# Performance work log

Measured on AMD Instinct MI355X. Metric: run time of the kernel, lower is better.

The kernel has to match this reference:

```python
"""Hybrid diffusion / flow-matching backbone layer over latent tokens (Griffin-style parallel merge).

Inputs:  x (BATCH, SEQ, D_MODEL) noisy latent tokens on a GRID_W-wide grid,
         c (BATCH, D_MODEL) conditioning vector, ctx (BATCH, CTX_LEN, D_MODEL) context tokens,
         c_ctx (D_MODEL,) learned conditioning vector for context tokens, plus per-layer weights
         stacked along a leading DEPTH axis.
Output:  latent stream (BATCH, SEQ, D_MODEL).
Per layer: adaLN(SiLU(c)) -> pre-RMSNorm -> one combined input projection -> parallel branches
  [multi-head latent attention with 2-D axial rotary decoupled key + QK-norm]
  [bidirectional S5 diagonal complex SSM + GELU/GLU]
 -> per-channel sigmoid-gated sum -> output projection -> gated residual;
 then adaLN -> pre-RMSNorm -> gated MLP with centred depthwise conv -> gated residual.
Context tokens run through the same weights (modulated by c_ctx) and read only context tokens.
"""
import math
import jax, jax.numpy as jnp
from jax import lax

D_MODEL = 1024
BATCH = 4
SEQ = 8192
DEPTH = 1

CTX_LEN = 256
GRID_W = 64
N_HEADS = 8
QK_NOPE = 64
QK_ROPE = 32
QK_DIM = QK_NOPE + QK_ROPE
V_DIM = 64
Q_LORA = 384
KV_LORA = 256
ATTN_WIDTH = N_HEADS * V_DIM
ROPE_THETA = 10000.0
ROPE_AXIS_PAIRS = QK_ROPE // 4
Q_BLOCK = 128
SSM_WIDTH = 512
SSM_GROUP = 16
SSM_GROUPS = SSM_WIDTH // SSM_GROUP
SSM_STATE = 64
FFN_HIDDEN = 2816
CONV_W = 3
N_BRANCH = 2
EPS = 1e-6
IN_SPLITS = (Q_LORA, Q_LORA + KV_LORA, Q_LORA + KV_LORA + QK_ROPE,
             Q_LORA + KV_LORA + QK_ROPE + SSM_WIDTH)
IN_WIDTH = Q_LORA + KV_LORA + QK_ROPE + SSM_WIDTH + N_BRANCH * D_MODEL


def rmsnorm(x, g):
    xf = x.astype(jnp.float32)
    y = xf * lax.rsqrt(jnp.mean(xf * xf, axis=-1, keepdims=True) + EPS)
    return (y * g.astype(jnp.float32)).astype(x.dtype)


def modulate(h, shift, scale):
    return h * (1.0 + scale) + shift


def axial_rope(rows):
    row = jnp.repeat(jnp.arange(rows), GRID_W)
    col = jnp.tile(jnp.arange(GRID_W), rows)
    freqs = ROPE_THETA ** (-jnp.arange(ROPE_AXIS_PAIRS, dtype=jnp.float32) / ROPE_AXIS_PAIRS)
    ang = jnp.concatenate([row[:, None] * freqs, col[:, None] * freqs], axis=-1)
    return jnp.cos(ang), jnp.sin(ang)


def apply_rope(t, cos, sin):
    nope, rope = t[..., :QK_NOPE], t[..., QK_NOPE:]
    r1, r2 = jnp.split(rope, 2, axis=-1)
    cs = cos[:, None, :].astype(t.dtype)
    sn = sin[:, None, :].astype(t.dtype)
    return jnp.concatenate([nope, r1 * cs - r2 * sn, r1 * sn + r2 * cs], axis=-1)


def mla_q(cq, p, cos, sin):
    b, n = cq.shape[:2]
    q = (rmsnorm(cq, p["q_a_g"]) @ p["w_uq"]).reshape(b, n, N_HEADS, QK_DIM)
    q = rmsnorm(q, p["q_norm_g"])
    return q if cos is None else apply_rope(q, cos, sin)


def mla_kv(ckv, krope, p, cos, sin):
    b, n = ckv.shape[:2]
    kv = (rmsnorm(ckv, p["kv_a_g"]) @ p["w_ukv"]).reshape(b, n, N_HEADS, QK_NOPE + V_DIM)
    k_nope, v = jnp.split(kv, [QK_NOPE], axis=-1)
    k_pe = jnp.broadcast_to(krope[:, :, None, :], (b, n, N_HEADS, QK_ROPE))
    k = rmsnorm(jnp.concatenate([k_nope, k_pe], axis=-1), p["k_norm_g"])
    if cos is not None:
        k = apply_rope(k, cos, sin)
    return k, v


def attend(q, k, v):
    s = jnp.einsum("bqhd,bkhd->bhqk", q, k, preferred_element_type=jnp.float32) * (QK_DIM ** -0.5)
    w = jax.nn.softmax(s, axis=-1).astype(v.dtype)
    return jnp.einsum("bhqk,bkhd->bqhd", w, v)


def latent_attention(q, k_lat, v_lat, k_ctx, v_ctx):
    k = jnp.concatenate([k_lat, k_ctx], axis=1)
    v = jnp.concatenate([v_lat, v_ctx], axis=1)
    b, n = q.shape[:2]
    qb = q.reshape(b, n // Q_BLOCK, Q_BLOCK, N_HEADS, QK_DIM).swapaxes(0, 1)
    o = lax.map(lambda qi: attend(qi, k, v), qb)
    return o.swapaxes(0, 1).reshape(b, n, ATTN_WIDTH)


def _ssm_combine(e_i, e_j):
    a_i, b_i = e_i
    a_j, b_j = e_j
    return a_j * a_i, a_j * b_i + b_j


def s5_states(u, p, init_f, init_b):
    b, n = u.shape[:2]
    ug = u.astype(jnp.float32).reshape(b, n, SSM_GROUPS, SSM_GROUP)
    bmat = lax.complex(p["b_re"].astype(jnp.float32), p["b_im"].astype(jnp.float32))
    out = []
    for sfx, init, reverse in (("f", init_f, False), ("b", init_b, True)):
        lam = lax.complex(p["lam_re_" + sfx].astype(jnp.float32), p["lam_im_" + sfx].astype(jnp.float32))
        dt = jnp.exp(p["log_dt_" + sfx].astype(jnp.float32))[:, None]
        lam_bar = jnp.exp(lam * dt)
        b_bar = ((lam_bar - 1.0) / lam)[..., None] * bmat
        bu = jnp.einsum("gnc,bsgc->bsgn", b_bar, ug)
        if init is not None:
            edge = n - 1 if reverse else 0
            bu = bu.at[:, edge].add(lam_bar * init)
        a = jnp.broadcast_to(lam_bar, bu.shape)
        _, xs = lax.associative_scan(_ssm_combine, (a, bu), reverse=reverse, axis=1)
        out.append(xs)
    return out[0], out[1]


def s5_readout(u, xs_f, xs_b, p):
    b, n = u.shape[:2]
    y = u.astype(jnp.float32) * p["d_skip"].astype(jnp.float32)
    for sfx, xs in (("f", xs_f), ("b", xs_b)):
        cm = lax.complex(p["c_re_" + sfx].astype(jnp.float32), p["c_im_" + sfx].astype(jnp.float32))
        y = y + jnp.einsum("gcn,bsgn->bsgc", cm, xs).real.reshape(b, n, SSM_WIDTH)
    return y.astype(u.dtype)


def ssm_glu(y, w_glu):
    val, gate = jnp.split(jax.nn.gelu(y) @ w_glu, 2, axis=-1)
    return val * jax.nn.sigmoid(gate)


def merge_branches(a, s, gate_logits, w_out):
    ga, gs = jnp.split(gate_logits, N_BRANCH, axis=-1)
    return (jax.nn.sigmoid(ga) * a + jax.nn.sigmoid(gs) * s) @ w_out


def dwconv3(u, w, bias):
    up = jnp.pad(u, ((0, 0), (1, 1), (0, 0)))
    return up[:, :-2] * w[0] + up[:, 1:-1] * w[1] + up[:, 2:] * w[2] + bias


def conv_ffn(h, p):
    u = dwconv3(h @ p["w_up"], p["conv_w"], p["conv_b"])
    val, gate = jnp.split(u, 2, axis=-1)
    return (jax.nn.silu(gate) * val) @ p["w_down"]


def hybrid_layer(x, ctx, c, c_ctx, p, cos, sin, update_ctx):
    mod = jax.nn.silu(c) @ p["w_mod"] + p["b_mod"]
    mod_ctx = jax.nn.silu(c_ctx) @ p["w_mod"] + p["b_mod"]
    sh1, sc1, g1, sh2, sc2, g2 = jnp.split(mod[:, None, :], 6, axis=-1)
    csh1, csc1, cg1, csh2, csc2, cg2 = jnp.split(mod_ctx, 6, axis=-1)

    h = modulate(rmsnorm(x, p["norm1_g"]), sh1, sc1)
    hc = modulate(rmsnorm(ctx, p["norm1_g"]), csh1, csc1)
    cq, ckv, kr, u, gl = jnp.split(h @ p["w_in"], IN_SPLITS, axis=-1)
    ccq, cckv, ckr, cu, cgl = jnp.split(hc @ p["w_in"], IN_SPLITS, axis=-1)

    k_c, v_c = mla_kv(cckv, ckr, p, None, None)
    xs_cf, xs_cb = s5_states(cu, p, None, None)

    q_l = mla_q(cq, p, cos, sin)
    k_l, v_l = mla_kv(ckv, kr, p, cos, sin)
    a_l = latent_attention(q_l, k_l, v_l, k_c, v_c) @ p["w_o_attn"]
    xs_f, xs_b = s5_states(u, p, xs_cf[:, -1], xs_cb[:, 0])
    s_l = ssm_glu(s5_readout(u, xs_f, xs_b, p), p["w_glu"])
    x = x + g1 * merge_branches(a_l, s_l, gl, p["w_out"])

    if update_ctx:
        a_c = attend(mla_q(ccq, p, None, None), k_c, v_c).reshape(ctx.shape[0], ctx.shape[1], ATTN_WIDTH)
        s_c = ssm_glu(s5_readout(cu, xs_cf, xs_cb, p), p["w_glu"])
        ctx = ctx + cg1 * merge_branches(a_c @ p["w_o_attn"], s_c, cgl, p["w_out"])

    x = x + g2 * conv_ffn(modulate(rmsnorm(x, p["norm2_g"]), sh2, sc2), p)
    if update_ctx:
        ctx = ctx + cg2 * conv_ffn(modulate(rmsnorm(ctx, p["norm2_g"]), csh2, csc2), p)
    return x, ctx


def setup_inputs(seed: int = 0) -> dict:
    key = jax.random.key(seed)
    ks = iter(jax.random.split(key, 48))
    L, D, G, N, F = DEPTH, D_MODEL, SSM_GROUPS, SSM_STATE, FFN_HIDDEN

    def nrm(shape, scale):
        return jax.random.normal(next(ks), shape, jnp.float32) * scale

    def gain(n):
        return 1.0 + nrm((L, n), 0.02)

    n_idx = jnp.arange(N, dtype=jnp.float32)
    out = {}
    out["x"] = nrm((BATCH, SEQ, D), 1.0)
    out["c"] = nrm((BATCH, D), 1.0)
    out["ctx"] = nrm((BATCH, CTX_LEN, D), 1.0)
    out["c_ctx"] = nrm((D,), 1.0)
    out["w_mod"] = nrm((L, D, 6 * D), 0.5 * D ** -0.5)
    out["b_mod"] = nrm((L, 6 * D), 0.01)
    out["norm1_g"] = gain(D)
    out["norm2_g"] = gain(D)
    out["w_in"] = nrm((L, D, IN_WIDTH), D ** -0.5)
    out["q_a_g"] = gain(Q_LORA)
    out["w_uq"] = nrm((L, Q_LORA, N_HEADS * QK_DIM), Q_LORA ** -0.5)
    out["kv_a_g"] = gain(KV_LORA)
    out["w_ukv"] = nrm((L, KV_LORA, N_HEADS * (QK_NOPE + V_DIM)), KV_LORA ** -0.5)
    out["q_norm_g"] = gain(QK_DIM)
    out["k_norm_g"] = gain(QK_DIM)
    out["w_o_attn"] = nrm((L, ATTN_WIDTH, D), ATTN_WIDTH ** -0.5)
    for sfx in ("f", "b"):
        out["lam_re_" + sfx] = -0.5 + nrm((L, G, N), 0.01)
        out["lam_im_" + sfx] = math.pi * n_idx + nrm((L, G, N), 0.01)
        out["log_dt_" + sfx] = jax.random.uniform(next(ks), (L, G), jnp.float32,
                                                  math.log(1e-3), math.log(1e-1))
        out["c_re_" + sfx] = nrm((L, G, SSM_GROUP, N), (2.0 * N) ** -0.5)
        out["c_im_" + sfx] = nrm((L, G, SSM_GROUP, N), (2.0 * N) ** -0.5)
    out["b_re"] = nrm((L, G, N, SSM_GROUP), (2.0 * SSM_GROUP) ** -0.5)
    out["b_im"] = nrm((L, G, N, SSM_GROUP), (2.0 * SSM_GROUP) ** -0.5)
    out["d_skip"] = nrm((L, SSM_WIDTH), 1.0)
    out["w_glu"] = nrm((L, SSM_WIDTH, 2 * D), SSM_WIDTH ** -0.5)
    out["w_out"] = nrm((L, D, D), D ** -0.5)
    out["w_up"] = nrm((L, D, 2 * F), D ** -0.5)
    out["conv_w"] = nrm((L, CONV_W, 2 * F), CONV_W ** -0.5)
    out["conv_b"] = nrm((L, 2 * F), 0.01)
    out["w_down"] = nrm((L, F, D), F ** -0.5)
    return out


def reference(x, c, ctx, c_ctx, w_mod, b_mod, norm1_g, norm2_g, w_in, q_a_g, w_uq, kv_a_g, w_ukv,
              q_norm_g, k_norm_g, w_o_attn,
              lam_re_f, lam_im_f, log_dt_f, c_re_f, c_im_f,
              lam_re_b, lam_im_b, log_dt_b, c_re_b, c_im_b,
              b_re, b_im, d_skip, w_glu, w_out, w_up, conv_w, conv_b, w_down):
    rows = x.shape[1] // GRID_W
    cos, sin = axial_rope(rows)
    for l in range(DEPTH):
        p = dict(w_mod=w_mod[l], b_mod=b_mod[l], norm1_g=norm1_g[l], norm2_g=norm2_g[l], w_in=w_in[l],
                 q_a_g=q_a_g[l], w_uq=w_uq[l], kv_a_g=kv_a_g[l], w_ukv=w_ukv[l],
                 q_norm_g=q_norm_g[l], k_norm_g=k_norm_g[l], w_o_attn=w_o_attn[l],
                 lam_re_f=lam_re_f[l], lam_im_f=lam_im_f[l], log_dt_f=log_dt_f[l],
                 c_re_f=c_re_f[l], c_im_f=c_im_f[l],
                 lam_re_b=lam_re_b[l], lam_im_b=lam_im_b[l], log_dt_b=log_dt_b[l],
                 c_re_b=c_re_b[l], c_im_b=c_im_b[l],
                 b_re=b_re[l], b_im=b_im[l], d_skip=d_skip[l], w_glu=w_glu[l], w_out=w_out[l],
                 w_up=w_up[l], conv_w=conv_w[l], conv_b=conv_b[l], w_down=w_down[l])
        x, ctx = hybrid_layer(x, ctx, c, c_ctx, p, cos, sin, update_ctx=(l < DEPTH - 1))
    return x
```

## Files before the change

### kernel.hip

```cpp
#include <hip/hip_runtime.h>
#include <hip/hip_cooperative_groups.h>
#include <cstdio>
#include <cstdint>
#include <cmath>
namespace cg = cooperative_groups;

typedef unsigned short bf16_t;
typedef short bf16x8 __attribute__((ext_vector_type(8)));
typedef float f32x4 __attribute__((ext_vector_type(4)));
typedef unsigned u32x4 __attribute__((ext_vector_type(4)));
typedef unsigned u32x2 __attribute__((ext_vector_type(2)));
__device__ __forceinline__ float bf2f(bf16_t v) { return __uint_as_float(((unsigned)v) << 16); }
__device__ __forceinline__ bf16_t f2bf(float f) { unsigned u = __float_as_uint(f); return (bf16_t)((u + 0x7fffu + ((u >> 16) & 1u)) >> 16); }
__device__ __forceinline__ unsigned pk2(float lo, float hi) { unsigned r; asm volatile("v_cvt_pk_bf16_f32 %0, %1, %2" : "=v"(r) : "v"(lo), "v"(hi)); return r; }
__device__ __forceinline__ float lo16(unsigned w) { return __uint_as_float(w << 16); }
__device__ __forceinline__ float hi16(unsigned w) { return __uint_as_float(w & 0xffff0000u); }
__device__ __forceinline__ float sigmoidf_(float v) { return __builtin_amdgcn_rcpf(1.f + __builtin_amdgcn_exp2f(-1.4426950408889634f * v)); }
__device__ __forceinline__ float gelu_tanh(float v) { const float u = 0.7978845608028654f * (v + 0.044715f * v * v * v); return v * sigmoidf_(2.f * u); }
__device__ __forceinline__ float fq_sum(float v) {
  auto a = __builtin_amdgcn_permlane16_swap(__float_as_uint(v), __float_as_uint(v), false, false); v = __uint_as_float(a[0]) + __uint_as_float(a[1]);
  auto b = __builtin_amdgcn_permlane32_swap(__float_as_uint(v), __float_as_uint(v), false, false); return __uint_as_float(b[0]) + __uint_as_float(b[1]);
}
__device__ __forceinline__ float xor32(float v, bool lower) {
  auto b = __builtin_amdgcn_permlane32_swap(__float_as_uint(v), __float_as_uint(v), false, false); return lower ? __uint_as_float(b[1]) : __uint_as_float(b[0]);
// ... 10 lines not shown
constexpr int SKV = SEQ + CTX;
constexpr int KP = 128;
constexpr int CL = 32;
constexpr int NCHL = SEQ / CL, NCHC = CTX / CL;
constexpr int UA_ROWS = 1280, UA_K = 768;
constexpr float EPS = 1e-6f;
constexpr float QSCALE = 0.10206207261596577f * 1.4426950408889634f;
constexpr int WIN_N = 3328;

constexpr size_t MiB = 1u << 20;
constexpr size_t WS_MOD = 0;
constexpr size_t WS_AL = 256 * 1024;
constexpr size_t WS_RSQ = 384 * 1024, WS_RSK = WS_RSQ + 135168, WS_RSR = WS_RSK + 135168;
constexpr size_t WS_BAR = 832 * 1024;
constexpr size_t WS_LBOUND = 320 * 1024;
constexpr size_t WS_RS2 = 65 * MiB;
constexpr size_t WS_BIAS2 = 65 * MiB + 256 * 1024;
constexpr size_t WS_ROPE = 1 * MiB;
constexpr size_t WS_WIN = 2 * MiB;
constexpr size_t WS_WUQ = 9 * MiB;
constexpr size_t WS_WUKV = 10 * MiB;
constexpr size_t WS_WO = 11 * MiB;
constexpr size_t WS_WGLU = 12 * MiB;
constexpr size_t WS_WOUT = 14 * MiB;
constexpr size_t WS_WUP = 16 * MiB;
constexpr size_t WS_WDN = 27 * MiB;
constexpr size_t WS_WT = 33 * MiB;
constexpr size_t WS_W1 = 57 * MiB;
constexpr size_t WS_H = 66 * MiB;
constexpr size_t WS_MS = 66 * MiB;
constexpr size_t WS_H2 = 66 * MiB;
constexpr size_t WS_Y = 66 * MiB;
// ... 228 lines not shown
#pragma unroll
      for (int n = 0; n < 2; ++n) g[bj][n] = *(const f32x4*)(mod + b * 6144 + goff + col0 + bj * 128 + 4 * n);
    f32x4 bb[2][8];
#define RES_LOAD(ai, mh, d) do { _Pragma("unroll") for (int mm = 0; mm < 2; ++mm) _Pragma("unroll") for (int bj = 0; bj < 2; ++bj) _Pragma("unroll") for (int n = 0; n < 2; ++n) \
      d[(mm * 2 + bj) * 2 + n] = *(const f32x4*)(base + (size_t)(row0 + (ai) * 128 + ((mh) * 2 + mm) * 16) * 1024 + col0 + bj * 128 + 4 * n); } while (0)
#define RES_DO(ai, mh, d) do { _Pragma("unroll") for (int mm = 0; mm < 2; ++mm) _Pragma("unroll") for (int bj = 0; bj < 2; ++bj) _Pragma("unroll") for (int n = 0; n < 2; ++n) \
      *(f32x4*)(out + (size_t)(row0 + (ai) * 128 + ((mh) * 2 + mm) * 16) * 1024 + col0 + bj * 128 + 4 * n) = d[(mm * 2 + bj) * 2 + n] + g[bj][n] * acc[ai][bj][(mh) * 2 + mm][n]; } while (0)
    RES_LOAD(0, 0, bb[0]); RES_LOAD(0, 1, bb[1]); RES_DO(0, 0, bb[0]);
    RES_LOAD(1, 0, bb[0]); RES_DO(0, 1, bb[1]);
    RES_LOAD(1, 1, bb[1]); RES_DO(1, 0, bb[0]); RES_DO(1, 1, bb[1]);
#undef RES_LOAD
#undef RES_DO
  }
};


struct EpiRes2 {
  static constexpr bool PERM = true, AFTER_DRAIN = false;
  const float* base; const float* mod; const float* n2g; float* out; bf16_t* XB; float* RS2;
  __device__ __forceinline__ void operator()(const f32x4 (&acc)[2][2][4][2], const Unit& u, int wr, int wc, int fr, int fq) const {
    const int col0 = u.pn * 256 + wc * 32 + 8 * fq, row0 = u.pm * 256 + wr * 64 + fr, b = (u.pm * 256) / SEQ;
    f32x4 g[2][2], gg[2][2];
#pragma unroll
    for (int bj = 0; bj < 2; ++bj)
#pragma unroll
      for (int n = 0; n < 2; ++n) { const int c = col0 + bj * 128 + 4 * n; g[bj][n] = *(const f32x4*)(mod + b * 6144 + 2048 + c); gg[bj][n] = *(const f32x4*)(n2g + c) * (*(const f32x4*)(mod + b * 6144 + 4096 + c) + 1.f); }
    f32x4 bb[2][4];
#define RES_LOAD(k, d) do { _Pragma("unroll") for (int bj = 0; bj < 2; ++bj) _Pragma("unroll") for (int n = 0; n < 2; ++n) \
      d[bj * 2 + n] = *(const f32x4*)(base + (size_t)(row0 + ((k) >> 2) * 128 + ((k) & 3) * 16) * 1024 + col0 + bj * 128 + 4 * n); } while (0)
#define RES_DO(k, d) do { const size_t r_ = (size_t)(row0 + ((k) >> 2) * 128 + ((k) & 3) * 16); float ss = 0.f; \
      _Pragma("unroll") for (int bj = 0; bj < 2; ++bj) { const f32x4 v0 = d[bj * 2] + g[bj][0] * acc[(k) >> 2][bj][(k) & 3][0], v1 = d[bj * 2 + 1] + g[bj][1] * acc[(k) >> 2][bj][(k) & 3][1]; \
        *(f32x4*)(out + r_ * 1024 + col0 + bj * 128) = v0; *(f32x4*)(out + r_ * 1024 + col0 + bj * 128 + 4) = v1; \
        ss += (v0[0] * v0[0] + v0[1] * v0[1]) + (v0[2] * v0[2] + v0[3] * v0[3]) + (v1[0] * v1[0] + v1[1] * v1[1]) + (v1[2] * v1[2] + v1[3] * v1[3]); \
        *(u32x4*)(XB + r_ * 1024 + col0 + bj * 128) = pack8(v0 * gg[bj][0], v1 * gg[bj][1]); } \
      ss = fq_sum(ss); if (fq == 0) atomicAdd(RS2 + r_, ss); } while (0)
    RES_LOAD(0, bb[0]);
#pragma unroll
    for (int k = 0; k < 8; ++k) { if (k + 1 < 8) RES_LOAD(k + 1, bb[(k + 1) & 1]); RES_DO(k, bb[k & 1]); }
#undef RES_LOAD
#undef RES_DO
  }
};

template <int CTRL> __device__ __forceinline__ float dppf(float old, float src) {
  return __builtin_bit_cast(float, __builtin_amdgcn_update_dpp(__builtin_bit_cast(int, old), __builtin_bit_cast(int, src), CTRL, 0xf, 0xf, false));
}
struct EpiUp {
  static constexpr bool PERM = true, AFTER_DRAIN = false;
  const float* conv_w; const float* conv_b; bf16_t* ACT; float* ex; const float* RS2; const float* bias2;
  template <bool PREV, bool NEXT>
  static __device__ __forceinline__ void shift4(f32x4& o, const f32x4 a, const f32x4 c, const f32x4 ap, const f32x4 cn, float m0, float m15) {
    float o0 = o[0], o1 = o[1], o2 = o[2], o3 = o[3];
    asm volatile("s_nop 1\n\t"
      "v_add_f32_dpp %0, %4, %0 row_shr:1 row_mask:0xf bank_mask:0xf bound_ctrl:1\n\tv_add_f32_dpp %0, %8, %0 row_shl:1 row_mask:0xf bank_mask:0xf bound_ctrl:1\n\t"
      "v_add_f32_dpp %1, %5, %1 row_shr:1 row_mask:0xf bank_mask:0xf bound_ctrl:1\n\tv_add_f32_dpp %1, %9, %1 row_shl:1 row_mask:0xf bank_mask:0xf bound_ctrl:1\n\t"
      "v_add_f32_dpp %2, %6, %2 row_shr:1 row_mask:0xf bank_mask:0xf bound_ctrl:1\n\tv_add_f32_dpp %2, %10, %2 row_shl:1 row_mask:0xf bank_mask:0xf bound_ctrl:1\n\t"
      "v_add_f32_dpp %3, %7, %3 row_shr:1 row_mask:0xf bank_mask:0xf bound_ctrl:1\n\tv_add_f32_dpp %3, %11, %3 row_shl:1 row_mask:0xf bank_mask:0xf bound_ctrl:1"
      : "+v"(o0), "+v"(o1), "+v"(o2), "+v"(o3) : "v"(a[0]), "v"(a[1]), "v"(a[2]), "v"(a[3]), "v"(c[0]), "v"(c[1]), "v"(c[2]), "v"(c[3]));
    if constexpr (PREV) asm volatile("s_nop 1\n\t"
      "v_fmac_f32_dpp %0, %4, %8 row_ror:1 row_mask:0xf bank_mask:0xf\n\tv_fmac_f32_dpp %1, %5, %8 row_ror:1 row_mask:0xf bank_mask:0xf\n\t"
      "v_fmac_f32_dpp %2, %6, %8 row_ror:1 row_mask:0xf bank_mask:0xf\n\tv_fmac_f32_dpp %3, %7, %8 row_ror:1 row_mask:0xf bank_mask:0xf"
      : "+v"(o0), "+v"(o1), "+v"(o2), "+v"(o3) : "v"(ap[0]), "v"(ap[1]), "v"(ap[2]), "v"(ap[3]), "v"(m0));
    if constexpr (NEXT) asm volatile("s_nop 1\n\t"
      "v_fmac_f32_dpp %0, %4, %8 row_ror:15 row_mask:0xf bank_mask:0xf\n\tv_fmac_f32_dpp %1, %5, %8 row_ror:15 row_mask:0xf bank_mask:0xf\n\t"
      "v_fmac_f32_dpp %2, %6, %8 row_ror:15 row_mask:0xf bank_mask:0xf\n\tv_fmac_f32_dpp %3, %7, %8 row_ror:15 row_mask:0xf bank_mask:0xf"
      : "+v"(o0), "+v"(o1), "+v"(o2), "+v"(o3) : "v"(cn[0]), "v"(cn[1]), "v"(cn[2]), "v"(cn[3]), "v"(m15));
    o = (f32x4){o0, o1, o2, o3};
  }
  __device__ __forceinline__ void operator()(const f32x4 (&acc)[2][2][4][2], const Unit& u, int wr_, int wc_, int fr_, int fq_) const {
    int fr = fr_, fq = fq_, wr = wr_, wc = wc_; asm volatile("" : "+v"(fr), "+v"(fq), "+s"(wr), "+s"(wc));
    const int b = u.pm / 33, ti = u.pm % 33, lc0 = wc * 32 + 8 * fq;
    float* rsL = ex + 2048;
#pragma unroll
    for (int ai = 0; ai < 2; ++ai) { const int seg = 2 * ai + wr;
#pragma unroll
      for (int m = 0; m < 4; ++m) { const int lr_ = ai * 128 + wr * 64 + m * 16 + fr; int t_ = 254 * ti - 1 + lr_; t_ = t_ < 0 ? 0 : (t_ > SEQ - 1 ? SEQ - 1 : t_);
        const float r_ = rsqrtf(RS2[b * SEQ + t_] * (1.f / 1024.f) + EPS); if (wc == 0 && fq == 0) rsL[lr_] = r_;
        if (m == 0 && fr == 0) {
#pragma unroll
          for (int bj = 0; bj < 2; ++bj)
#pragma unroll
            for (int n = 0; n < 2; ++n) *(f32x4*)(ex + ((seg * 2 + 0) * 2 + bj) * 128 + lc0 + 4 * n) = acc[ai][bj][0][n] * r_; }
        if (m == 3 && fr == 15) {
#pragma unroll
          for (int bj = 0; bj < 2; ++bj)
#pragma unroll
            for (int n = 0; n < 2; ++n) *(f32x4*)(ex + ((seg * 2 + 1) * 2 + bj) * 128 + lc0 + 4 * n) = acc[ai][bj][3][n] * r_; } } }
    asm volatile("s_waitcnt lgkmcnt(0)" ::: "memory"); __builtin_amdgcn_s_barrier(); asm volatile("" ::: "memory");
    const float m0 = fr == 0 ? 1.f : 0.f, m15 = fr == 15 ? 1.f : 0.f;
    const bool zp = (ti == 0 && wr == 0 && fr == 0), zn = (ti == 32 && wr == 1 && fr == 1);
#pragma unroll
    for (int n = 0; n < 2; ++n) {
      const int col = u.pn * 128 + lc0 + 4 * n;
      f32x4 w0[2], w1[2], w2[2], bs[2];
#pragma unroll
      for (int bj = 0; bj < 2; ++bj) { w0[bj] = *(const f32x4*)(conv_w + bj * FH + col); w1[bj] = *(const f32x4*)(conv_w + 5632 + bj * FH + col); w2[bj] = *(const f32x4*)(conv_w + 2 * 5632 + bj * FH + col); bs[bj] = *(const f32x4*)(conv_b + bj * FH + col);
        bs[bj] += *(const f32x4*)(bias2 + b * 5632 + u.pn * 256 + bj * 128 + lc0 + 4 * n) * (w0[bj] + w1[bj] + w2[bj]); }
#pragma unroll
      for (int ai = 0; ai < 2; ++ai) { const int seg = 2 * ai + wr;
        f32x4 ap[2], en[2];
#pragma unroll
        for (int bj = 0; bj < 2; ++bj) {
          const f32x4 pe = seg > 0 ? *(const f32x4*)(ex + (((seg - 1) * 2 + 1) * 2 + bj) * 128 + lc0 + 4 * n) : (f32x4){0.f, 0.f, 0.f, 0.f};
          const f32x4 ne = seg < 3 ? *(const f32x4*)(ex + (((seg + 1) * 2 + 0) * 2 + bj) * 128 + lc0 + 4 * n) : (f32x4){0.f, 0.f, 0.f, 0.f};
          ap[bj] = w0[bj] * pe; en[bj] = w2[bj] * ne; }
#pragma unroll
        for (int m = 0; m < 4; ++m) {
          f32x4 vg[2]; const int lrm = ai * 128 + wr * 64 + m * 16 + fr; const float rsm = rsL[lrm], rsn = rsL[lrm + (m < 3 ? 16 : 0)];
#pragma unroll
          for (int bj = 0; bj < 2; ++bj) {
            const f32x4 x = acc[ai][bj][m][n] * rsm;
            f32x4 a = w0[bj] * x, c = w2[bj] * x, o = w1[bj] * x + bs[bj];
            if (ai == 0 && m == 0) { if (zp) a = (f32x4){0.f, 0.f, 0.f, 0.f}; if (zn) c = (f32x4){0.f, 0.f, 0.f, 0.f};
              if ((ti == 0 && wr == 0) || (ti == 32 && wr == 1)) { const f32x4 b2 = *(const f32x4*)(bias2 + b * 5632 + u.pn * 256 + bj * 128 + lc0 + 4 * n);
                if (ti == 0 && wr == 0 && fr == 1) o -= b2 * w0[bj]; if (ti == 32 && wr == 1 && fr == 0) o -= b2 * w2[bj]; } }
            if (m == 0) { o += ap[bj] * m0; const f32x4 cn = w2[bj] * (acc[ai][bj][1][n] * rsn); shift4<false, true>(o, a, c, a, cn, m0, m15); }
            else if (m == 3) { o += en[bj] * m15; shift4<true, false>(o, a, c, ap[bj], c, m0, m15); }
            else { const f32x4 cn = w2[bj] * (acc[ai][bj][m == 3 ? 3 : m + 1][n] * rsn); shift4<true, true>(o, a, c, ap[bj], cn, m0, m15); }
            ap[bj] = a; vg[bj] = o; }
          const int lr = ai * 128 + wr * 64 + m * 16 + fr, t = 254 * ti - 1 + lr;
          { const f32x4 val = vg[0], gate = vg[1];
            u32x2 w; w.x = pk2(gate[0] * sigmoidf_(gate[0]) * val[0], gate[1] * sigmoidf_(gate[1]) * val[1]); w.y = pk2(gate[2] * sigmoidf_(gate[2]) * val[2], gate[3] * sigmoidf_(gate[3]) * val[3]);
            if (lr >= 1 && lr <= 254 && t < SEQ) *(u32x2*)(ACT + ((size_t)(b * SEQ + t)) * FH + col) = w; } }
      }
    }
  }
};
struct UpOrder {
  pg8::TileOrder T; const char* A;
  __device__ bool next(int i, Unit& u) const {
    if (!T.next(i, u)) return false;
    const int b = u.pm / 33, ti = u.pm % 33; u.a = A + ((long)(b * SEQ + 254 * ti - 1)) * 2048; return true;
  }
};


struct EpiS {
  static constexpr bool PERM = true, AFTER_DRAIN = false;
// ... 409 lines not shown
      for (int k = kg * 64; k < kg * 64 + 64; ++k) { const float w = w_mod[(size_t)k * 6144 + col];
#pragma unroll
        for (int r = 0; r < 5; ++r) a[r] += sil[k * 5 + r] * w; }
#pragma unroll
      for (int r = 0; r < 5; ++r) red[(kg * 5 + r) * 32 + (tid & 31)] = a[r];
      __syncthreads();
      if (tid < 160) { const int r = tid >> 5, q = tid & 31; float s = 0.f; for (int g = 0; g < 16; ++g) s += red[(g * 5 + r) * 32 + q]; mod[r * 6144 + it * 32 + q] = s + b_mod[it * 32 + q]; }
      __syncthreads();
    } }
  for (int task = G - 1 - blk; task < 64; task += G) ssm_tables(p, lds, task >> 1, task & 1);
  if (blk == 0 && tid == 0) { float mq = 0.f, mk = 0.f; for (int d = 0; d < QKD; ++d) { mq = fmaxf(mq, fabsf(p.in[I_QNG][d])); mk = fmaxf(mk, fabsf(p.in[I_KNG][d])); } *(float*)(ws + WS_LBOUND) = QSCALE * (float)QKD * mq * mk; }
  { float* tab = (float*)(ws + WS_ROPE);
    for (int idx = blk * 512 + tid; idx < SEQ * 16; idx += G * 512) { const int t = idx >> 4, i = idx & 15; const float freq = powf(10000.f, -(float)(i & 7) / 8.f);
      const float ang = (float)(i < 8 ? (t >> 6) : (t & 63)) * freq; tab[idx * 2] = cosf(ang); tab[idx * 2 + 1] = sinf(ang); } }
  { float* z = (float*)(ws + WS_RSQ); for (int i = blk * 512 + tid; i < 2 * 33792; i += G * 512) z[i] = 0.f; }
  { float* z = (float*)(ws + WS_RS2); for (int i = blk * 512 + tid; i < NTOK; i += G * 512) z[i] = 0.f; }
  { u32x4* z = (u32x4*)((bf16_t*)(ws + WS_WIN) + (size_t)1184 * 1024); for (int i = blk * 512 + tid; i < 96 * 1024 / 8; i += G * 512) z[i] = (u32x4){0u, 0u, 0u, 0u}; }
  if (G < 128 || blk < G - 64)
  { float* scr = (float*)(lds + 16384 + wave * 8704); const int nb_ = G < 128 ? G : G - 64; const int gw = blk * 8 + wave, NGW = nb_ * 8;
    constexpr int I1 = 16 * 101, I2 = 6 * 24, I3 = 4 * 32, I4 = 8 * 32, I5 = 8 * 64, I6 = 16 * 32, I7 = 16 * 176, I8 = 44 * 32;
    for (int it = gw; it < I1 + I2 + I3 + I4 + I5 + I6 + I7 + I8; it += NGW) {
      int r = it;
      if (r < I1) { const int kb = r / 101, nb = r % 101, n0 = nb * 32; tr_item(p.in[I_WIN], INW, kb * 64, n0, (bf16_t*)(ws + WS_WIN), 1024, n0 < 1184 ? n0 : n0 + 96, nullptr, scr, lane); continue; } r -= I1;
      if (r < I2) { const int kb = r / 24, nb = r % 24; const int n0 = nb * 32, hd = n0 / 96; tr_item(p.in[I_WUQ], 768, kb * 64, n0, (bf16_t*)(ws + WS_WUQ), 384, (hd >> 1) * 256 + (hd & 1) * 96 + n0 % 96, p.in[I_QAG], scr, lane); continue; } r -= I2;
      if (r < I3) { const int kb = r / 32, nb = r % 32; tr_item(p.in[I_WUKV], 1024, kb * 64, nb * 32, (bf16_t*)(ws + WS_WUKV), 256, nb * 32, p.in[I_KVAG], scr, lane); continue; } r -= I3;
      if (r < I4) { const int kb = r / 32, nb = r % 32; tr_item(p.in[I_WOA], 1024, kb * 64, nb * 32, (bf16_t*)(ws + WS_WO), 512, nb * 32, nullptr, scr, lane); continue; } r -= I4;
      if (r < I5) { const int kb = r / 64, nb = r % 64; tr_item(p.in[I_WGLU], 2048, kb * 64, nb * 32, (bf16_t*)(ws + WS_WGLU), 512, glu_row(nb * 32, 1024), nullptr, scr, lane); continue; } r -= I5;
      if (r < I6) { const int kb = r / 32, nb = r % 32; tr_item(p.in[I_WOUT], 1024, kb * 64, nb * 32, (bf16_t*)(ws + WS_WOUT), 1024, nb * 32, nullptr, scr, lane); continue; } r -= I6;
      if (r < I7) { const int kb = r / 176, nb = r % 176; tr_item(p.in[I_WUP], 5632, kb * 64, nb * 32, (bf16_t*)(ws + WS_WUP), 1024, glu_row(nb * 32, FH), nullptr, scr, lane); continue; } r -= I7;
      { const int kb = r / 32, nb = r % 32; tr_item(p.in[I_WDN], 1024, kb * 64, nb * 32, (bf16_t*)(ws + WS_WDN), FH, nb * 32, nullptr, scr, lane); }
    } }
}

__device__ __forceinline__ void phase_norm(const float* xin, const float* ctxin, const float* g, const float* mod, int shoff, int scoff, bf16_t* H, int nrows) {
  const int lane = threadIdx.x & 63, gw = blockIdx.x * 8 + (threadIdx.x >> 6), NGW = gridDim.x * 8;
  auto rowsrc = [&](int row, bool ok, const float*& src, int& mr) { if (!ok) { src = xin; mr = 0; } else if (row < NTOK) { src = xin + (size_t)row * 1024; mr = row / SEQ; } else { src = ctxin + (size_t)(row - NTOK) * 1024; mr = 4; } };
  f32x4 v0[4], v1[4]; int mr0 = 0, mr1 = 0;
  if (gw < nrows) { const float* s0; const float* s1; rowsrc(gw, true, s0, mr0); rowsrc(gw + NGW, gw + NGW < nrows, s1, mr1);
#pragma unroll
    for (int j = 0; j < 4; ++j) { v0[j] = ((const f32x4*)s0 + lane)[64 * j]; v1[j] = ((const f32x4*)s1 + lane)[64 * j]; } }
  for (int row0 = gw; row0 < nrows; row0 += 2 * NGW) {
    const int row1 = row0 + NGW; const bool has1 = row1 < nrows;
    const int nr0 = row0 + 2 * NGW, nr1 = nr0 + NGW; f32x4 n0[4], n1[4]; int nm0 = 0, nm1 = 0;
    if (nr0 < nrows) { const float* s0; const float* s1; rowsrc(nr0, true, s0, nm0); rowsrc(nr1, nr1 < nrows, s1, nm1);
#pragma unroll
      for (int j = 0; j < 4; ++j) { n0[j] = ((const f32x4*)s0 + lane)[64 * j]; n1[j] = ((const f32x4*)s1 + lane)[64 * j]; } }
    float s0 = 0.f, s1 = 0.f;
#pragma unroll
    for (int j = 0; j < 4; ++j) { s0 += (v0[j][0] * v0[j][0] + v0[j][1] * v0[j][1]) + (v0[j][2] * v0[j][2] + v0[j][3] * v0[j][3]); s1 += (v1[j][0] * v1[j][0] + v1[j][1] * v1[j][1]) + (v1[j][2] * v1[j][2] + v1[j][3] * v1[j][3]); }
    const float rs0 = rsqrtf(wave_sum(s0) * (1.f / 1024.f) + EPS), rs1 = rsqrtf(wave_sum(s1) * (1.f / 1024.f) + EPS);
    const float* m0 = mod + mr0 * 6144; const float* m1 = mod + mr1 * 6144; u32x2* o0 = (u32x2*)(H + (size_t)row0 * 1024) + lane; u32x2* o1 = (u32x2*)(H + (size_t)row1 * 1024) + lane;
#pragma unroll
    for (int j = 0; j < 4; ++j) { const int c0 = 256 * j + 4 * lane; const f32x4 gg = *(const f32x4*)(g + c0);
      { const f32x4 sc = *(const f32x4*)(m0 + scoff + c0), sh = *(const f32x4*)(m0 + shoff + c0); const f32x4 y = v0[j] * rs0 * gg * (sc + 1.f) + sh; u32x2 w; w.x = pk2(y[0], y[1]); w.y = pk2(y[2], y[3]); o0[64 * j] = w; }
      if (has1) { const f32x4 sc = *(const f32x4*)(m1 + scoff + c0), sh = *(const f32x4*)(m1 + shoff + c0); const f32x4 y = v1[j] * rs1 * gg * (sc + 1.f) + sh; u32x2 w; w.x = pk2(y[0], y[1]); w.y = pk2(y[2], y[3]); o1[64 * j] = w; } }
#pragma unroll
    for (int j = 0; j < 4; ++j) { v0[j] = n0[j]; v1[j] = n1[j]; }
    mr0 = nm0; mr1 = nm1;
  }
}

#define LAS __attribute__((address_space(3)))
#define XB_TMO      128
#define XB_XCNT(j)  (256  + 64 * (j))
#define XB_XSUB(j)  (1280 + 64 * (j))
#define XB_XGEN(j)  (2304 + 64 * (j))
#define XB_TOP      3328
#define XB_TOPGEN   3392
#define XCD_BAR_WORDS 3456
#define XB_SPIN_CAP (1u << 18)
// ... 68 lines not shown
#define PHSYNC(x) do { if (ph_lo <= (x) && (x) < ph_hi) { if (ph_hi >= 1000) grid.sync(); else xcd_barrier(xbar); } } while (0)
enum { PH_PRO = 0, PH_HN, PH_G1, PH_QKV, PH_SCAN, PH_SSMO, PH_GLU, PH_ATT, PH_WO, PH_WOUT, PH_HN2, PH_UP, PH_DOWN, PH_COUNT };
__global__ void __launch_bounds__(512, 2) mega(Params p) {
  extern __shared__ __attribute__((aligned(16))) unsigned char lds[];
  cg::grid_group grid = cg::this_grid();
  char* ws = p.ws; const int G = gridDim.x, blk = blockIdx.x, ph_lo = p.ph_lo, ph_hi = p.ph_hi;
  PG8_LAS unsigned char* ring = (PG8_LAS unsigned char*)lds;
  float* mod = (float*)(ws + WS_MOD);
  volatile LAS unsigned* bst = (volatile LAS unsigned*)((LAS unsigned char*)lds + 131072 + 12288);
  if (threadIdx.x < 2) bst[threadIdx.x] = 0u;
  __syncthreads();
  const XcdBarrier xbar = xcd_barrier_post((unsigned*)(ws + WS_BAR), bst);
  {
    if (PHX(PH_PRO)) for (int rep_ = 0; rep_ < NREP(PH_PRO); ++rep_) phase_pro(p, lds);
    PHSYNC(PH_PRO);
    if (PHX(PH_HN)) { phase_norm(p.in[I_X], p.in[I_CTX], p.in[I_N1G], mod, 0, 1024, (bf16_t*)(ws + WS_H), MALL);
      { const int lane = threadIdx.x & 63; const bf16_t* WU = (const bf16_t*)(ws + WS_WUP); float* B2 = (float*)(ws + WS_BIAS2);
        for (int r = blk * 8 + (threadIdx.x >> 6); r < 5632; r += G * 8) { float wv[16]; unpack8(*(const u32x4*)(WU + (size_t)r * 1024 + lane * 16), *(float(*)[8])&wv[0]); unpack8(*(const u32x4*)(WU + (size_t)r * 1024 + lane * 16 + 8), *(float(*)[8])&wv[8]);
#pragma unroll
          for (int bb_ = 0; bb_ < 4; ++bb_) { float a_ = 0.f;
#pragma unroll
            for (int e = 0; e < 16; ++e) a_ += wv[e] * mod[bb_ * 6144 + 3072 + lane * 16 + e];
            a_ = wave_sum(a_); if (lane == 0) B2[bb_ * 5632 + r] = a_; } } } }
    PHSYNC(PH_HN);
    if (PHX(PH_G1)) for (int rep_ = 0; rep_ < NREP(PH_G1); ++rep_) {
      pg8::Gemm g{1024, 1024, 1024}; InOrder S; S.T.init(ws + WS_H, 1024, ws + WS_WIN, 1024, NTOK, WIN_N, G, blk); S.G = G; S.c = blk; S.A = ws + WS_H; S.B = ws + WS_WIN;
      EpiIn E{(bf16_t*)(ws + WS_CQ), (bf16_t*)(ws + WS_CKV), (bf16_t*)(ws + WS_KR), (bf16_t*)(ws + WS_UA), (bf16_t*)(ws + WS_GL), (float*)(ws + WS_RSQ), (float*)(ws + WS_RSK), (float*)(ws + WS_RSR)};
      pg8::gemm_phase<EpiIn, InOrder, true, true>(ring, g, S, E);
    }
    PHSYNC(PH_G1);
    if (PHX(PH_QKV)) for (int rep_ = 0; rep_ < NREP(PH_QKV); ++rep_) {
      const float* rope = (const float*)(ws + WS_ROPE); float* ex = (float*)(lds + 131072);
#ifndef NO_Q
      { int kq = QL; asm volatile("" : "+s"(kq));
        pg8::Gemm g{kq, QL, QL}; pg8::TileOrder S; S.init(ws + WS_CQ, QL, ws + WS_WUQ, QL, NTOK, 1024, G, blk);
        EpiQ E{(const float*)(ws + WS_RSQ), p.in[I_QNG], rope, (bf16_t*)(ws + WS_Q), ex};
#ifdef Q_TRIV
        EpiS E2{(float*)(ws + WS_S)}; pg8::gemm_phase<EpiS, pg8::TileOrder, true, true>(ring, g, S, E2); }
// ... 60 lines not shown
        if (fastsm) att::attn_unit<true>((const bf16_t*)(ws + WS_Q) + ((size_t)bh * SEQ + qb * 256) * QKD, (const bf16_t*)(ws + WS_K) + (size_t)bh * SKV * KP, (const bf16_t*)(ws + WS_V) + (size_t)bh * SKV * VD,
                       (bf16_t*)(ws + WS_O) + ((size_t)(b * SEQ + qb * 256)) * AW + h * VD, SKV, (char*)lds);
        else att::attn_unit<false>((const bf16_t*)(ws + WS_Q) + ((size_t)bh * SEQ + qb * 256) * QKD, (const bf16_t*)(ws + WS_K) + (size_t)bh * SKV * KP, (const bf16_t*)(ws + WS_V) + (size_t)bh * SKV * VD,
                       (bf16_t*)(ws + WS_O) + ((size_t)(b * SEQ + qb * 256)) * AW + h * VD, SKV, (char*)lds);
      }
    }
    PHSYNC(PH_ATT);
    if (PHX(PH_WO)) for (int rep_ = 0; rep_ < NREP(PH_WO); ++rep_) {
      pg8::Gemm g{512, 512, 512}; pg8::TileOrder S; S.init(ws + WS_O, 512, ws + WS_WO, 512, NTOK, 1024, G, blk);
      EpiWo E{(const bf16_t*)(ws + WS_GL), (const bf16_t*)(ws + WS_MS), (bf16_t*)(ws + WS_MM)};
      pg8::gemm_phase<EpiWo, pg8::TileOrder, true, true>(ring, g, S, E);
    }
    PHSYNC(PH_WO);
    if (PHX(PH_WOUT)) for (int rep_ = 0; rep_ < NREP(PH_WOUT); ++rep_) {
      pg8::Gemm g{1024, 1024, 1024}; pg8::TileOrder S; S.init(ws + WS_MM, 1024, ws + WS_WOUT, 1024, NTOK, 1024, G, blk);
      EpiRes2 E{p.in[I_X], mod, p.in[I_N2G], p.out, (bf16_t*)(ws + WS_H2), (float*)(ws + WS_RS2)};
      pg8::gemm_phase<EpiRes2, pg8::TileOrder, true, true>(ring, g, S, E);
    }
    PHSYNC(PH_WOUT);
    if (PHX(PH_UP)) for (int rep_ = 0; rep_ < NREP(PH_UP); ++rep_) {
      pg8::Gemm g{1024, 1024, 1024}; UpOrder S; S.T.init(ws + WS_H2, 1024, ws + WS_WUP, 1024, 132 * 256, 5632, G, blk); S.A = ws + WS_H2;
      EpiUp E{p.in[I_CONVW], p.in[I_CONVB], (bf16_t*)(ws + WS_ACT), (float*)(lds + 131072), (const float*)(ws + WS_RS2), (const float*)(ws + WS_BIAS2)};
      pg8::gemm_phase<EpiUp, UpOrder, true, true>(ring, g, S, E);
    }
    PHSYNC(PH_UP);
    if (PHX(PH_DOWN)) for (int rep_ = 0; rep_ < NREP(PH_DOWN); ++rep_) {
      pg8::Gemm g{FH, FH, FH}; pg8::TileOrder S; S.init(ws + WS_ACT, FH, ws + WS_WDN, FH, NTOK, 1024, G, blk);
      EpiRes E{p.out, mod, 5120, p.out};
      pg8::gemm_phase<EpiRes, pg8::TileOrder, true, true>(ring, g, S, E);
    }
  }
}

extern "C" void kernel_launch(void* const* d_in, const int* in_sizes, int n_in, void* d_out, int out_size, void* d_ws, size_t ws_size, hipStream_t stream) {
  static int grid = 0;
  if (grid == 0) {
    if (n_in != 35 || ws_size < WS_NEED) { fprintf(stderr, "kernel_launch: bad args n_in %d ws %zu\n", n_in, ws_size); grid = -1; return; }
// ... 25 lines not shown
```

Measured before the change: 2.248 ms.

## Replace fused second-norm epilogue with separate RMSNorm phase before up-projection

Removes the fused residual-plus-RMSNorm epilogue that accumulated row sums of squares with atomics and deferred the per-row scale and shift-bias correction into the up-projection epilogue. The output projection now uses the plain gated-residual epilogue, and a dedicated norm phase rebuilds the normalized bf16 input, which also removes the precomputed bias2 matvec and the RS2 zeroing. The norm kernel's loads and stores are widened to 8-element packs, and the up-projection epilogue now combines two 4-element stores into one 16-byte store. This trades an extra grid sync plus a full re-read of the output activations for a simpler epilogue without atomics.

```diff
diff --git a/kernel.hip b/kernel.hip
--- a/kernel.hip
+++ b/kernel.hip
@@ -48,8 +48,6 @@
 constexpr size_t WS_RSQ = 384 * 1024, WS_RSK = WS_RSQ + 135168, WS_RSR = WS_RSK + 135168;
 constexpr size_t WS_BAR = 832 * 1024;
 constexpr size_t WS_LBOUND = 320 * 1024;
-constexpr size_t WS_RS2 = 65 * MiB;
-constexpr size_t WS_BIAS2 = 65 * MiB + 256 * 1024;
 constexpr size_t WS_ROPE = 1 * MiB;
 constexpr size_t WS_WIN = 2 * MiB;
 constexpr size_t WS_WUQ = 9 * MiB;
@@ -308,40 +306,12 @@
   }
 };
 
-
-struct EpiRes2 {
-  static constexpr bool PERM = true, AFTER_DRAIN = false;
-  const float* base; const float* mod; const float* n2g; float* out; bf16_t* XB; float* RS2;
-  __device__ __forceinline__ void operator()(const f32x4 (&acc)[2][2][4][2], const Unit& u, int wr, int wc, int fr, int fq) const {
-    const int col0 = u.pn * 256 + wc * 32 + 8 * fq, row0 = u.pm * 256 + wr * 64 + fr, b = (u.pm * 256) / SEQ;
-    f32x4 g[2][2], gg[2][2];
-#pragma unroll
-    for (int bj = 0; bj < 2; ++bj)
-#pragma unroll
-      for (int n = 0; n < 2; ++n) { const int c = col0 + bj * 128 + 4 * n; g[bj][n] = *(const f32x4*)(mod + b * 6144 + 2048 + c); gg[bj][n] = *(const f32x4*)(n2g + c) * (*(const f32x4*)(mod + b * 6144 + 4096 + c) + 1.f); }
-    f32x4 bb[2][4];
-#define RES_LOAD(k, d) do { _Pragma("unroll") for (int bj = 0; bj < 2; ++bj) _Pragma("unroll") for (int n = 0; n < 2; ++n) \
-      d[bj * 2 + n] = *(const f32x4*)(base + (size_t)(row0 + ((k) >> 2) * 128 + ((k) & 3) * 16) * 1024 + col0 + bj * 128 + 4 * n); } while (0)
-#define RES_DO(k, d) do { const size_t r_ = (size_t)(row0 + ((k) >> 2) * 128 + ((k) & 3) * 16); float ss = 0.f; \
-      _Pragma("unroll") for (int bj = 0; bj < 2; ++bj) { const f32x4 v0 = d[bj * 2] + g[bj][0] * acc[(k) >> 2][bj][(k) & 3][0], v1 = d[bj * 2 + 1] + g[bj][1] * acc[(k) >> 2][bj][(k) & 3][1]; \
-        *(f32x4*)(out + r_ * 1024 + col0 + bj * 128) = v0; *(f32x4*)(out + r_ * 1024 + col0 + bj * 128 + 4) = v1; \
-        ss += (v0[0] * v0[0] + v0[1] * v0[1]) + (v0[2] * v0[2] + v0[3] * v0[3]) + (v1[0] * v1[0] + v1[1] * v1[1]) + (v1[2] * v1[2] + v1[3] * v1[3]); \
-        *(u32x4*)(XB + r_ * 1024 + col0 + bj * 128) = pack8(v0 * gg[bj][0], v1 * gg[bj][1]); } \
-      ss = fq_sum(ss); if (fq == 0) atomicAdd(RS2 + r_, ss); } while (0)
-    RES_LOAD(0, bb[0]);
-#pragma unroll
-    for (int k = 0; k < 8; ++k) { if (k + 1 < 8) RES_LOAD(k + 1, bb[(k + 1) & 1]); RES_DO(k, bb[k & 1]); }
-#undef RES_LOAD
-#undef RES_DO
-  }
-};
-
 template <int CTRL> __device__ __forceinline__ float dppf(float old, float src) {
   return __builtin_bit_cast(float, __builtin_amdgcn_update_dpp(__builtin_bit_cast(int, old), __builtin_bit_cast(int, src), CTRL, 0xf, 0xf, false));
 }
 struct EpiUp {
   static constexpr bool PERM = true, AFTER_DRAIN = false;
-  const float* conv_w; const float* conv_b; bf16_t* ACT; float* ex; const float* RS2; const float* bias2;
+  const float* conv_w; const float* conv_b; bf16_t* ACT; float* ex;
   template <bool PREV, bool NEXT>
   static __device__ __forceinline__ void shift4(f32x4& o, const f32x4 a, const f32x4 c, const f32x4 ap, const f32x4 cn, float m0, float m15) {
     float o0 = o[0], o1 = o[1], o2 = o[2], o3 = o[3];
@@ -361,35 +331,30 @@
       : "+v"(o0), "+v"(o1), "+v"(o2), "+v"(o3) : "v"(cn[0]), "v"(cn[1]), "v"(cn[2]), "v"(cn[3]), "v"(m15));
     o = (f32x4){o0, o1, o2, o3};
   }
-  __device__ __forceinline__ void operator()(const f32x4 (&acc)[2][2][4][2], const Unit& u, int wr_, int wc_, int fr_, int fq_) const {
-    int fr = fr_, fq = fq_, wr = wr_, wc = wc_; asm volatile("" : "+v"(fr), "+v"(fq), "+s"(wr), "+s"(wc));
+  __device__ __forceinline__ void operator()(const f32x4 (&acc)[2][2][4][2], const Unit& u, int wr, int wc, int fr, int fq) const {
     const int b = u.pm / 33, ti = u.pm % 33, lc0 = wc * 32 + 8 * fq;
-    float* rsL = ex + 2048;
 #pragma unroll
     for (int ai = 0; ai < 2; ++ai) { const int seg = 2 * ai + wr;
-#pragma unroll
-      for (int m = 0; m < 4; ++m) { const int lr_ = ai * 128 + wr * 64 + m * 16 + fr; int t_ = 254 * ti - 1 + lr_; t_ = t_ < 0 ? 0 : (t_ > SEQ - 1 ? SEQ - 1 : t_);
-        const float r_ = rsqrtf(RS2[b * SEQ + t_] * (1.f / 1024.f) + EPS); if (wc == 0 && fq == 0) rsL[lr_] = r_;
-        if (m == 0 && fr == 0) {
-#pragma unroll
-          for (int bj = 0; bj < 2; ++bj)
-#pragma unroll
-            for (int n = 0; n < 2; ++n) *(f32x4*)(ex + ((seg * 2 + 0) * 2 + bj) * 128 + lc0 + 4 * n) = acc[ai][bj][0][n] * r_; }
-        if (m == 3 && fr == 15) {
-#pragma unroll
-          for (int bj = 0; bj < 2; ++bj)
-#pragma unroll
-            for (int n = 0; n < 2; ++n) *(f32x4*)(ex + ((seg * 2 + 1) * 2 + bj) * 128 + lc0 + 4 * n) = acc[ai][bj][3][n] * r_; } } }
+      if (fr == 0) {
+#pragma unroll
+        for (int bj = 0; bj < 2; ++bj)
+#pragma unroll
+          for (int n = 0; n < 2; ++n) *(f32x4*)(ex + ((seg * 2 + 0) * 2 + bj) * 128 + lc0 + 4 * n) = acc[ai][bj][0][n]; }
+      if (fr == 15) {
+#pragma unroll
+        for (int bj = 0; bj < 2; ++bj)
+#pragma unroll
+          for (int n = 0; n < 2; ++n) *(f32x4*)(ex + ((seg * 2 + 1) * 2 + bj) * 128 + lc0 + 4 * n) = acc[ai][bj][3][n]; } }
     asm volatile("s_waitcnt lgkmcnt(0)" ::: "memory"); __builtin_amdgcn_s_barrier(); asm volatile("" ::: "memory");
     const float m0 = fr == 0 ? 1.f : 0.f, m15 = fr == 15 ? 1.f : 0.f;
     const bool zp = (ti == 0 && wr == 0 && fr == 0), zn = (ti == 32 && wr == 1 && fr == 1);
+    u32x2 hold[2][4];
 #pragma unroll
     for (int n = 0; n < 2; ++n) {
       const int col = u.pn * 128 + lc0 + 4 * n;
       f32x4 w0[2], w1[2], w2[2], bs[2];
 #pragma unroll
-      for (int bj = 0; bj < 2; ++bj) { w0[bj] = *(const f32x4*)(conv_w + bj * FH + col); w1[bj] = *(const f32x4*)(conv_w + 5632 + bj * FH + col); w2[bj] = *(const f32x4*)(conv_w + 2 * 5632 + bj * FH + col); bs[bj] = *(const f32x4*)(conv_b + bj * FH + col);
-        bs[bj] += *(const f32x4*)(bias2 + b * 5632 + u.pn * 256 + bj * 128 + lc0 + 4 * n) * (w0[bj] + w1[bj] + w2[bj]); }
+      for (int bj = 0; bj < 2; ++bj) { w0[bj] = *(const f32x4*)(conv_w + bj * FH + col); w1[bj] = *(const f32x4*)(conv_w + 5632 + bj * FH + col); w2[bj] = *(const f32x4*)(conv_w + 2 * 5632 + bj * FH + col); bs[bj] = *(const f32x4*)(conv_b + bj * FH + col); }
 #pragma unroll
       for (int ai = 0; ai < 2; ++ai) { const int seg = 2 * ai + wr;
         f32x4 ap[2], en[2];
@@ -400,22 +365,21 @@
           ap[bj] = w0[bj] * pe; en[bj] = w2[bj] * ne; }
 #pragma unroll
         for (int m = 0; m < 4; ++m) {
-          f32x4 vg[2]; const int lrm = ai * 128 + wr * 64 + m * 16 + fr; const float rsm = rsL[lrm], rsn = rsL[lrm + (m < 3 ? 16 : 0)];
+          f32x4 vg[2];
 #pragma unroll
           for (int bj = 0; bj < 2; ++bj) {
-            const f32x4 x = acc[ai][bj][m][n] * rsm;
+            const f32x4 x = acc[ai][bj][m][n];
             f32x4 a = w0[bj] * x, c = w2[bj] * x, o = w1[bj] * x + bs[bj];
-            if (ai == 0 && m == 0) { if (zp) a = (f32x4){0.f, 0.f, 0.f, 0.f}; if (zn) c = (f32x4){0.f, 0.f, 0.f, 0.f};
-              if ((ti == 0 && wr == 0) || (ti == 32 && wr == 1)) { const f32x4 b2 = *(const f32x4*)(bias2 + b * 5632 + u.pn * 256 + bj * 128 + lc0 + 4 * n);
-                if (ti == 0 && wr == 0 && fr == 1) o -= b2 * w0[bj]; if (ti == 32 && wr == 1 && fr == 0) o -= b2 * w2[bj]; } }
-            if (m == 0) { o += ap[bj] * m0; const f32x4 cn = w2[bj] * (acc[ai][bj][1][n] * rsn); shift4<false, true>(o, a, c, a, cn, m0, m15); }
+            if (ai == 0 && m == 0) { if (zp) a = (f32x4){0.f, 0.f, 0.f, 0.f}; if (zn) c = (f32x4){0.f, 0.f, 0.f, 0.f}; }
+            if (m == 0) { o += ap[bj] * m0; const f32x4 cn = w2[bj] * acc[ai][bj][1][n]; shift4<false, true>(o, a, c, a, cn, m0, m15); }
             else if (m == 3) { o += en[bj] * m15; shift4<true, false>(o, a, c, ap[bj], c, m0, m15); }
-            else { const f32x4 cn = w2[bj] * (acc[ai][bj][m == 3 ? 3 : m + 1][n] * rsn); shift4<true, true>(o, a, c, ap[bj], cn, m0, m15); }
+            else { const f32x4 cn = w2[bj] * acc[ai][bj][m == 3 ? 3 : m + 1][n]; shift4<true, true>(o, a, c, ap[bj], cn, m0, m15); }
             ap[bj] = a; vg[bj] = o; }
           const int lr = ai * 128 + wr * 64 + m * 16 + fr, t = 254 * ti - 1 + lr;
           { const f32x4 val = vg[0], gate = vg[1];
             u32x2 w; w.x = pk2(gate[0] * sigmoidf_(gate[0]) * val[0], gate[1] * sigmoidf_(gate[1]) * val[1]); w.y = pk2(gate[2] * sigmoidf_(gate[2]) * val[2], gate[3] * sigmoidf_(gate[3]) * val[3]);
-            if (lr >= 1 && lr <= 254 && t < SEQ) *(u32x2*)(ACT + ((size_t)(b * SEQ + t)) * FH + col) = w; } }
+            if (n == 0) hold[ai][m] = w;
+            else if (lr >= 1 && lr <= 254 && t < SEQ) { u32x4 w4; w4.x = hold[ai][m].x; w4.y = hold[ai][m].y; w4.z = w.x; w4.w = w.y; *(u32x4*)(ACT + ((size_t)(b * SEQ + t)) * FH + col - 4) = w4; } } }
       }
     }
   }
@@ -855,7 +819,6 @@
     for (int idx = blk * 512 + tid; idx < SEQ * 16; idx += G * 512) { const int t = idx >> 4, i = idx & 15; const float freq = powf(10000.f, -(float)(i & 7) / 8.f);
       const float ang = (float)(i < 8 ? (t >> 6) : (t & 63)) * freq; tab[idx * 2] = cosf(ang); tab[idx * 2 + 1] = sinf(ang); } }
   { float* z = (float*)(ws + WS_RSQ); for (int i = blk * 512 + tid; i < 2 * 33792; i += G * 512) z[i] = 0.f; }
-  { float* z = (float*)(ws + WS_RS2); for (int i = blk * 512 + tid; i < NTOK; i += G * 512) z[i] = 0.f; }
   { u32x4* z = (u32x4*)((bf16_t*)(ws + WS_WIN) + (size_t)1184 * 1024); for (int i = blk * 512 + tid; i < 96 * 1024 / 8; i += G * 512) z[i] = (u32x4){0u, 0u, 0u, 0u}; }
   if (G < 128 || blk < G - 64)
   { float* scr = (float*)(lds + 16384 + wave * 8704); const int nb_ = G < 128 ? G : G - 64; const int gw = blk * 8 + wave, NGW = nb_ * 8;
@@ -879,22 +842,24 @@
   f32x4 v0[4], v1[4]; int mr0 = 0, mr1 = 0;
   if (gw < nrows) { const float* s0; const float* s1; rowsrc(gw, true, s0, mr0); rowsrc(gw + NGW, gw + NGW < nrows, s1, mr1);
 #pragma unroll
-    for (int j = 0; j < 4; ++j) { v0[j] = ((const f32x4*)s0 + lane)[64 * j]; v1[j] = ((const f32x4*)s1 + lane)[64 * j]; } }
+    for (int j = 0; j < 4; ++j) { v0[j] = ((const f32x4*)s0)[128 * (j >> 1) + 2 * lane + (j & 1)]; v1[j] = ((const f32x4*)s1)[128 * (j >> 1) + 2 * lane + (j & 1)]; } }
   for (int row0 = gw; row0 < nrows; row0 += 2 * NGW) {
     const int row1 = row0 + NGW; const bool has1 = row1 < nrows;
     const int nr0 = row0 + 2 * NGW, nr1 = nr0 + NGW; f32x4 n0[4], n1[4]; int nm0 = 0, nm1 = 0;
     if (nr0 < nrows) { const float* s0; const float* s1; rowsrc(nr0, true, s0, nm0); rowsrc(nr1, nr1 < nrows, s1, nm1);
 #pragma unroll
-      for (int j = 0; j < 4; ++j) { n0[j] = ((const f32x4*)s0 + lane)[64 * j]; n1[j] = ((const f32x4*)s1 + lane)[64 * j]; } }
+      for (int j = 0; j < 4; ++j) { n0[j] = ((const f32x4*)s0)[128 * (j >> 1) + 2 * lane + (j & 1)]; n1[j] = ((const f32x4*)s1)[128 * (j >> 1) + 2 * lane + (j & 1)]; } }
     float s0 = 0.f, s1 = 0.f;
 #pragma unroll
     for (int j = 0; j < 4; ++j) { s0 += (v0[j][0] * v0[j][0] + v0[j][1] * v0[j][1]) + (v0[j][2] * v0[j][2] + v0[j][3] * v0[j][3]); s1 += (v1[j][0] * v1[j][0] + v1[j][1] * v1[j][1]) + (v1[j][2] * v1[j][2] + v1[j][3] * v1[j][3]); }
     const float rs0 = rsqrtf(wave_sum(s0) * (1.f / 1024.f) + EPS), rs1 = rsqrtf(wave_sum(s1) * (1.f / 1024.f) + EPS);
-    const float* m0 = mod + mr0 * 6144; const float* m1 = mod + mr1 * 6144; u32x2* o0 = (u32x2*)(H + (size_t)row0 * 1024) + lane; u32x2* o1 = (u32x2*)(H + (size_t)row1 * 1024) + lane;
-#pragma unroll
-    for (int j = 0; j < 4; ++j) { const int c0 = 256 * j + 4 * lane; const f32x4 gg = *(const f32x4*)(g + c0);
-      { const f32x4 sc = *(const f32x4*)(m0 + scoff + c0), sh = *(const f32x4*)(m0 + shoff + c0); const f32x4 y = v0[j] * rs0 * gg * (sc + 1.f) + sh; u32x2 w; w.x = pk2(y[0], y[1]); w.y = pk2(y[2], y[3]); o0[64 * j] = w; }
-      if (has1) { const f32x4 sc = *(const f32x4*)(m1 + scoff + c0), sh = *(const f32x4*)(m1 + shoff + c0); const f32x4 y = v1[j] * rs1 * gg * (sc + 1.f) + sh; u32x2 w; w.x = pk2(y[0], y[1]); w.y = pk2(y[2], y[3]); o1[64 * j] = w; } }
+    const float* m0 = mod + mr0 * 6144; const float* m1 = mod + mr1 * 6144; u32x4* o0 = (u32x4*)(H + (size_t)row0 * 1024) + lane; u32x4* o1 = (u32x4*)(H + (size_t)row1 * 1024) + lane;
+#pragma unroll
+    for (int jj = 0; jj < 2; ++jj) { const int c0 = 512 * jj + 8 * lane; const f32x4 ga = *(const f32x4*)(g + c0), gb = *(const f32x4*)(g + c0 + 4);
+      { const f32x4 sca = *(const f32x4*)(m0 + scoff + c0), scb = *(const f32x4*)(m0 + scoff + c0 + 4), sha = *(const f32x4*)(m0 + shoff + c0), shb = *(const f32x4*)(m0 + shoff + c0 + 4);
+        o0[64 * jj] = pack8(v0[2 * jj] * rs0 * ga * (sca + 1.f) + sha, v0[2 * jj + 1] * rs0 * gb * (scb + 1.f) + shb); }
+      if (has1) { const f32x4 sca = *(const f32x4*)(m1 + scoff + c0), scb = *(const f32x4*)(m1 + scoff + c0 + 4), sha = *(const f32x4*)(m1 + shoff + c0), shb = *(const f32x4*)(m1 + shoff + c0 + 4);
+        o1[64 * jj] = pack8(v1[2 * jj] * rs1 * ga * (sca + 1.f) + sha, v1[2 * jj + 1] * rs1 * gb * (scb + 1.f) + shb); } }
 #pragma unroll
     for (int j = 0; j < 4; ++j) { v0[j] = n0[j]; v1[j] = n1[j]; }
     mr0 = nm0; mr1 = nm1;
@@ -993,14 +958,7 @@
   {
     if (PHX(PH_PRO)) for (int rep_ = 0; rep_ < NREP(PH_PRO); ++rep_) phase_pro(p, lds);
     PHSYNC(PH_PRO);
-    if (PHX(PH_HN)) { phase_norm(p.in[I_X], p.in[I_CTX], p.in[I_N1G], mod, 0, 1024, (bf16_t*)(ws + WS_H), MALL);
-      { const int lane = threadIdx.x & 63; const bf16_t* WU = (const bf16_t*)(ws + WS_WUP); float* B2 = (float*)(ws + WS_BIAS2);
-        for (int r = blk * 8 + (threadIdx.x >> 6); r < 5632; r += G * 8) { float wv[16]; unpack8(*(const u32x4*)(WU + (size_t)r * 1024 + lane * 16), *(float(*)[8])&wv[0]); unpack8(*(const u32x4*)(WU + (size_t)r * 1024 + lane * 16 + 8), *(float(*)[8])&wv[8]);
-#pragma unroll
-          for (int bb_ = 0; bb_ < 4; ++bb_) { float a_ = 0.f;
-#pragma unroll
-            for (int e = 0; e < 16; ++e) a_ += wv[e] * mod[bb_ * 6144 + 3072 + lane * 16 + e];
-            a_ = wave_sum(a_); if (lane == 0) B2[bb_ * 5632 + r] = a_; } } } }
+    if (PHX(PH_HN)) { phase_norm(p.in[I_X], p.in[I_CTX], p.in[I_N1G], mod, 0, 1024, (bf16_t*)(ws + WS_H), MALL); }
     PHSYNC(PH_HN);
     if (PHX(PH_G1)) for (int rep_ = 0; rep_ < NREP(PH_G1); ++rep_) {
       pg8::Gemm g{1024, 1024, 1024}; InOrder S; S.T.init(ws + WS_H, 1024, ws + WS_WIN, 1024, NTOK, WIN_N, G, blk); S.G = G; S.c = blk; S.A = ws + WS_H; S.B = ws + WS_WIN;
@@ -1091,13 +1049,15 @@
     PHSYNC(PH_WO);
     if (PHX(PH_WOUT)) for (int rep_ = 0; rep_ < NREP(PH_WOUT); ++rep_) {
       pg8::Gemm g{1024, 1024, 1024}; pg8::TileOrder S; S.init(ws + WS_MM, 1024, ws + WS_WOUT, 1024, NTOK, 1024, G, blk);
-      EpiRes2 E{p.in[I_X], mod, p.in[I_N2G], p.out, (bf16_t*)(ws + WS_H2), (float*)(ws + WS_RS2)};
-      pg8::gemm_phase<EpiRes2, pg8::TileOrder, true, true>(ring, g, S, E);
+      EpiRes E{p.in[I_X], mod, 2048, p.out};
+      pg8::gemm_phase<EpiRes, pg8::TileOrder, true, true>(ring, g, S, E);
     }
     PHSYNC(PH_WOUT);
+    if (PHX(PH_HN2)) { phase_norm(p.out, nullptr, p.in[I_N2G], mod, 3072, 4096, (bf16_t*)(ws + WS_H2), NTOK); }
+    PHSYNC(PH_HN2);
     if (PHX(PH_UP)) for (int rep_ = 0; rep_ < NREP(PH_UP); ++rep_) {
       pg8::Gemm g{1024, 1024, 1024}; UpOrder S; S.T.init(ws + WS_H2, 1024, ws + WS_WUP, 1024, 132 * 256, 5632, G, blk); S.A = ws + WS_H2;
-      EpiUp E{p.in[I_CONVW], p.in[I_CONVB], (bf16_t*)(ws + WS_ACT), (float*)(lds + 131072), (const float*)(ws + WS_RS2), (const float*)(ws + WS_BIAS2)};
+      EpiUp E{p.in[I_CONVW], p.in[I_CONVB], (bf16_t*)(ws + WS_ACT), (float*)(lds + 131072)};
       pg8::gemm_phase<EpiUp, UpOrder, true, true>(ring, g, S, E);
     }
     PHSYNC(PH_UP);
```

Result: faster. 2.192 ms (-2.5%).
